# Performance work log

Hardware: AMD Instinct MI355X
Metric: run time of the kernel (lower is better)

The kernel has to match this reference:

```python
"""Hybrid decoder trunk: DEPTH layers of a single pre-norm mixer sub-layer with three parallel
causal token mixers (xLSTM mLSTM, FoX forgetting attention, multi-scale causal pooling), merged by
per-channel sigmoid gates (Griffin-style), followed by one output projection and a residual add.
A final RMSNorm closes the trunk.

Input  x: (BATCH, SEQ, D_MODEL) float32
Output  : (BATCH, SEQ, D_MODEL)
"""
import jax, jax.numpy as jnp
from jax import lax
import numpy as np

D_MODEL = 1024
BATCH = 2
SEQ = 8192
DEPTH = 2

ML_HEADS = 4
ML_WIDTH = D_MODEL
ML_HEAD_DIM = ML_WIDTH // ML_HEADS
ML_CHUNK = 64
CONV_WIDTH = 4
FOX_HEADS = 8
FOX_WIDTH = D_MODEL
FOX_HEAD_DIM = FOX_WIDTH // FOX_HEADS
Q_BLOCK = 128
POOL_GROUPS = 4
POOL_WIDTH = D_MODEL
POOL_GROUP_DIM = POOL_WIDTH // POOL_GROUPS
POOL_WINDOWS = (2, 4, 8, 16)
N_BRANCH = 3
EPS = 1e-6

SPLIT_SIZES = ((ML_WIDTH,) * 5 + (ML_HEADS,) * 2 + (FOX_WIDTH,) * 4 + (FOX_HEADS,)
               + (POOL_WIDTH,) * 2 + (N_BRANCH * D_MODEL,))
N_IN = sum(SPLIT_SIZES)
SPLIT_POINTS = tuple(np.cumsum(SPLIT_SIZES)[:-1].tolist())


def rmsnorm(x, g):
    xf = x.astype(jnp.float32)
    r = lax.rsqrt(jnp.mean(xf * xf, axis=-1, keepdims=True) + EPS)
    return (xf * r).astype(x.dtype) * g


def causal_depthwise_conv(x, w):
    K = w.shape[0]
    S = x.shape[1]
    xp = jnp.pad(x, ((0, 0), (K - 1, 0), (0, 0)))
    out = xp[:, 0:S] * w[0]
    for kk in range(1, K):
        out = out + xp[:, kk:kk + S] * w[kk]
    return out


def mlstm_chunkwise(q, k, v, i_pre, f_pre):
    """Stabilised mLSTM, chunkwise-parallel. q,k,v: (B,S,H,dh); i_pre,f_pre: (B,S,H).
    Returns h: (B,S,H,dh) float32 (before output gate)."""
    B, S, H, dh = q.shape
    L = ML_CHUNK
    nc = S // L
    q = q.astype(jnp.float32) * (dh ** -0.5)
    k = k.astype(jnp.float32)
    v = v.astype(jnp.float32)
    log_f = jax.nn.log_sigmoid(f_pre.astype(jnp.float32))
    i_g = i_pre.astype(jnp.float32)

    def to_chunks(a):
        a = a.reshape((B, nc, L, H) + a.shape[3:])
        return jnp.moveaxis(a, (1, 3), (0, 2))

    tri = jnp.tril(jnp.ones((L, L), dtype=bool))

    def step(carry, inp):
        C, n, m = carry
        qc, kc, vc, ic, fc = inp
        b = jnp.cumsum(fc, axis=-1)
        D = b[..., :, None] - b[..., None, :] + ic[..., None, :]
        D = jnp.where(tri, D, -jnp.inf)
        inter = b + m[..., None]
        m_t = jnp.maximum(inter, jnp.max(D, axis=-1))
        w_inter = jnp.exp(inter - m_t)
        P = jnp.exp(D - m_t[..., None]) * jnp.einsum('bhtd,bhsd->bhts', qc, kc)
        num = (w_inter[..., None] * jnp.einsum('bhvk,bhtk->bhtv', C, qc)
               + jnp.einsum('bhts,bhsv->bhtv', P, vc))
        den = w_inter * jnp.einsum('bhk,bhtk->bht', n, qc) + jnp.sum(P, axis=-1)
        h = num / jnp.maximum(jnp.abs(den), jnp.exp(-m_t))[..., None]
        bL = b[..., -1]
        dec = bL[..., None] - b + ic
        m_new = jnp.maximum(bL + m, jnp.max(dec, axis=-1))
        w_s = jnp.exp(dec - m_new[..., None])
        w_old = jnp.exp(bL + m - m_new)
        C_new = w_old[..., None, None] * C + jnp.einsum('bhsv,bhsk->bhvk', vc * w_s[..., None], kc)
        n_new = w_old[..., None] * n + jnp.einsum('bhs,bhsk->bhk', w_s, kc)
        return (C_new, n_new, m_new), h

    init = (jnp.zeros((B, H, dh, dh), jnp.float32),
            jnp.zeros((B, H, dh), jnp.float32),
            jnp.zeros((B, H), jnp.float32))
    _, hs = lax.scan(step, init, (to_chunks(q), to_chunks(k), to_chunks(v),
                                  to_chunks(i_g), to_chunks(log_f)))
    hs = jnp.moveaxis(hs, (0, 2), (1, 3))
    return hs.reshape(B, S, H, dh)


def forgetting_attention(q, k, v, f_pre):
    """FoX causal softmax attention with cumulative log-forget bias, swept in 128-query blocks.
    q,k,v: (B,S,H,dh); f_pre: (B,S,H). Returns (B,S,H,dh)."""
    B, S, H, dh = q.shape
    scale = dh ** -0.5
    q = jnp.moveaxis(q, 2, 1)
    k = jnp.moveaxis(k, 2, 1)
    v = jnp.moveaxis(v, 2, 1)
    F = jnp.moveaxis(jnp.cumsum(jax.nn.log_sigmoid(f_pre.astype(jnp.float32)), axis=1), 2, 1)
    k_pos = jnp.arange(S)

    def block(i):
        start = i * Q_BLOCK
        qb = lax.dynamic_slice_in_dim(q, start, Q_BLOCK, axis=2)
        Fb = lax.dynamic_slice_in_dim(F, start, Q_BLOCK, axis=2)
        s = (jnp.einsum('bhqd,bhkd->bhqk', qb, k).astype(jnp.float32) * scale
             + Fb[..., :, None] - F[..., None, :])
        q_pos = start + jnp.arange(Q_BLOCK)
        s = jnp.where(k_pos[None, :] <= q_pos[:, None], s, -jnp.inf)
        p = jax.nn.softmax(s, axis=-1).astype(v.dtype)
        return jnp.einsum('bhqk,bhkd->bhqd', p, v)

    out = lax.map(block, jnp.arange(S // Q_BLOCK))
    out = jnp.moveaxis(out, 0, 2).reshape(B, H, S, dh)
    return jnp.moveaxis(out, 1, 2)


def multiscale_pool(u, pool_w, pool_scale):
    """Causal multi-scale pooling: group g averages a trailing window POOL_WINDOWS[g]
    (cumulative-sum form) minus the token itself, then a per-group linear map and a
    per-channel scale. u: (B,S,POOL_WIDTH)."""
    B, S, W = u.shape
    uf = u.astype(jnp.float32)
    cs = jnp.concatenate([jnp.zeros((B, 1, W), jnp.float32), jnp.cumsum(uf, axis=1)], axis=1)
    cs = cs.reshape(B, S + 1, POOL_GROUPS, POOL_GROUP_DIM)
    ug = uf.reshape(B, S, POOL_GROUPS, POOL_GROUP_DIM)
    t = jnp.arange(S)[:, None]
    win = jnp.array(POOL_WINDOWS, dtype=jnp.int32)[None, :]
    lo = jnp.maximum(t + 1 - win, 0)
    g_idx = jnp.arange(POOL_GROUPS)[None, :]
    win_sum = cs[:, 1:] - cs[:, lo, g_idx]
    cnt = jnp.minimum(t + 1, win).astype(jnp.float32)
    d = win_sum / cnt[None, :, :, None] - ug
    y = jnp.einsum('bsgc,gcd->bsgd', d, pool_w.astype(jnp.float32)).reshape(B, S, W)
    return (y * pool_scale).astype(u.dtype)


def hybrid_layer(x, norm_g, w_in, conv_w, ml_bi, ml_bf, ml_norm_g, fox_bf,
                 pool_w, pool_scale, w_branch, w_out):
    B, S, _ = x.shape
    h = rmsnorm(x, norm_g)
    proj = jnp.einsum('bsd,dn->bsn', h, w_in)
    (aq, ak, av, ao, az, ai, af, bq, bk, bv, bz, bf, cu, cz, gates) = jnp.split(proj, SPLIT_POINTS, axis=-1)

    qk = jax.nn.silu(causal_depthwise_conv(jnp.concatenate([aq, ak], axis=-1), conv_w))
    aq, ak = jnp.split(qk, 2, axis=-1)
    hA = mlstm_chunkwise(aq.reshape(B, S, ML_HEADS, ML_HEAD_DIM),
                         ak.reshape(B, S, ML_HEADS, ML_HEAD_DIM),
                         av.reshape(B, S, ML_HEADS, ML_HEAD_DIM),
                         ai + ml_bi, af + ml_bf)
    hA = hA * lax.rsqrt(jnp.mean(hA * hA, axis=-1, keepdims=True) + EPS)
    yA = (hA.reshape(B, S, ML_WIDTH).astype(x.dtype) * ml_norm_g
          * jax.nn.sigmoid(ao) * jax.nn.silu(az))

    hB = forgetting_attention(bq.reshape(B, S, FOX_HEADS, FOX_HEAD_DIM),
                              bk.reshape(B, S, FOX_HEADS, FOX_HEAD_DIM),
                              bv.reshape(B, S, FOX_HEADS, FOX_HEAD_DIM),
                              bf + fox_bf)
    yB = hB.reshape(B, S, FOX_WIDTH) * jax.nn.silu(bz)

    yC = multiscale_pool(cu, pool_w, pool_scale) * jax.nn.silu(cz)

    ys = jnp.stack([yA, yB, yC], axis=2)
    yb = jnp.einsum('bsnw,nwd->bsnd', ys, w_branch)
    g = jax.nn.sigmoid(gates.reshape(B, S, N_BRANCH, D_MODEL))
    merged = jnp.sum(g * yb, axis=2)
    return x + jnp.einsum('bsd,de->bse', merged, w_out)


def setup_inputs(seed: int = 0) -> dict:
    key = jax.random.key(seed)
    ks = jax.random.split(key, 16)
    f32 = jnp.float32
    nrm = lambda k, shape: jax.random.normal(k, shape, f32)
    x = nrm(ks[0], (BATCH, SEQ, D_MODEL))
    norm_g = 1.0 + 0.02 * nrm(ks[1], (DEPTH, D_MODEL))
    w_in = nrm(ks[2], (DEPTH, D_MODEL, N_IN)) * D_MODEL ** -0.5
    conv_w = nrm(ks[3], (DEPTH, CONV_WIDTH, 2 * ML_WIDTH)) * CONV_WIDTH ** -0.5
    ml_bi = 0.1 * nrm(ks[4], (DEPTH, ML_HEADS))
    ml_bf = jnp.linspace(3.0, 6.0, ML_HEADS, dtype=f32)[None, :] + 0.1 * nrm(ks[5], (DEPTH, ML_HEADS))
    ml_norm_g = 1.0 + 0.02 * nrm(ks[6], (DEPTH, ML_WIDTH))
    fox_bf = jnp.linspace(0.0, 4.0, FOX_HEADS, dtype=f32)[None, :] + 0.1 * nrm(ks[7], (DEPTH, FOX_HEADS))
    pool_w = nrm(ks[8], (DEPTH, POOL_GROUPS, POOL_GROUP_DIM, POOL_GROUP_DIM)) * POOL_GROUP_DIM ** -0.5
    pool_scale = 1.0 + 0.02 * nrm(ks[9], (DEPTH, POOL_WIDTH))
    w_branch = nrm(ks[10], (DEPTH, N_BRANCH, ML_WIDTH, D_MODEL)) * ML_WIDTH ** -0.5
    w_out = nrm(ks[11], (DEPTH, D_MODEL, D_MODEL)) * D_MODEL ** -0.5
    final_g = 1.0 + 0.02 * nrm(ks[12], (D_MODEL,))
    return {"x": x, "norm_g": norm_g, "w_in": w_in, "conv_w": conv_w, "ml_bi": ml_bi,
            "ml_bf": ml_bf, "ml_norm_g": ml_norm_g, "fox_bf": fox_bf, "pool_w": pool_w,
            "pool_scale": pool_scale, "w_branch": w_branch, "w_out": w_out, "final_g": final_g}


def reference(x, norm_g, w_in, conv_w, ml_bi, ml_bf, ml_norm_g, fox_bf,
              pool_w, pool_scale, w_branch, w_out, final_g):
    for l in range(DEPTH):
        x = hybrid_layer(x, norm_g[l], w_in[l], conv_w[l], ml_bi[l], ml_bf[l], ml_norm_g[l],
                         fox_bf[l], pool_w[l], pool_scale[l], w_branch[l], w_out[l])
    return rmsnorm(x, final_g)
```

## Files before the change

### kernel.hip

```cpp
#include <hip/hip_runtime.h>
#include <hip/hip_cooperative_groups.h>
#include <cstdio>
#include <cstdint>
namespace cg = cooperative_groups;

#ifndef MK_MULTI
#define MK_MULTI 0
#endif

namespace pg8 {
#define PG8_LAS __attribute__((address_space(3)))
typedef unsigned short bf16_t;
typedef short bf16x8 __attribute__((ext_vector_type(8)));
typedef float f32x4 __attribute__((ext_vector_type(4)));
typedef unsigned u32x4 __attribute__((ext_vector_type(4)));
constexpr int BM = 256, BK = 64, HALF = 128, HTB = HALF * BK * 2  , STAGE_BYTES = 8 * HTB, NXCD = 8, WGM = 8;

__host__ __device__ __forceinline__ int lds_byte(int r, int c) { const int st = (r >> 4) * 2 + (c >> 5), rr = r & 15, cc = c & 31, ob = rr * 64 + cc * 2; return st * 1024 + (ob ^ (((ob >> 9) & 1) << 5)); }
__host__ __device__ __forceinline__ void stage_rc(int b, int& R, int& C) { const int st = b / 1024, sb = b % 1024, swz = sb ^ (((sb >> 9) & 1) << 5); R = (st >> 1) * 16 + swz / 64; C = (st & 1) * 32 + (swz % 64) / 2; }
__host__ __device__ __forceinline__ int perm32(int rho) { const int n = rho >> 4, i = rho & 15; return 8 * (i >> 2) + 4 * n + (i & 3); }

struct Unit { int pm, pn, z; };
struct Gemm { const bf16_t* A; const bf16_t* Bt; int lda, ldb, K; };

// ... 490 lines not shown
#pragma unroll 2
        for (int i = 0; i < 16; ++i) { Mrun = fmaxf(Mrun, As[tid * 16 + i]); Ms[tid * 16 + i] = Mrun; }
        __syncthreads();
        if ((tid & 31) == 31) sm[32 + (tid >> 5)] = Mrun;
        __syncthreads();
        const float Mend = sm[32 + (tid >> 5)];
        float* A2 = (float*)(ws + OFF_A2) + (size_t)bx * S + tid * 16; float* M2 = (float*)(ws + OFF_M2) + (size_t)bx * S + tid * 16;
        float* EM = (float*)(ws + OFF_EM) + (size_t)bx * S + tid * 16; float* WK = (float*)(ws + OFF_WK) + (size_t)bx * S + tid * 16;
#pragma unroll 2
        for (int i = 0; i < 16; ++i) { const float av = As[tid * 16 + i], Mv = Ms[tid * 16 + i], F = Fs[tid * 16 + i];
            A2[i] = av * LOG2E; M2[i] = Mv * LOG2E; EM[i] = expf(-(F + Mv)); WK[i] = expf(av - Mend); }
        float* MP = (float*)(ws + OFF_MP2) + bx * 32;
        if (tid == 0) MP[0] = 0.f;
        if (tid < 16) MP[tid + 1] = sm[32 + tid] * LOG2E;
        __syncthreads();
    } else if (bx < 24) {
        const int bh = bx - 8, b = bh >> 3, h = bh & 7; const float bfv = a.in[7][l * 8 + h];
        float run = 0.f;
#pragma unroll 2
        for (int i = 0; i < 16; ++i) { const size_t row = (size_t)b * S + tid * 16 + i; run += logsig(gates[row * 16 + 8 + h] + bfv); Fs[tid * 16 + i] = run; }
        const float pre = block_excl_scan_add(run, sm, tid);
        float* F2 = (float*)(ws + OFF_F2) + (size_t)bh * S + tid * 16;
#pragma unroll 2
        for (int i = 0; i < 16; ++i) F2[i] = (Fs[tid * 16 + i] + pre) * LOG2E;
        __syncthreads();
    }
}

__device__ __forceinline__ void phase_conv(const Args& a, int l, LAS unsigned char* lds, int tid) {
    const bool dry = PROBE_RPT ? (a.dry != 0) : false;
    unsigned char* ws = a.ws;
    const float* cw = a.in[3] + (size_t)l * 4 * 2048;
    const bf16_t* halo = (const bf16_t*)(ws + OFF_HALO);
    const float* WK = (const float*)(ws + OFF_WK);
    LAS float* raw = (LAS float*)lds;
    LAS float* tb = raw + 67 * 65 + 3;
    const int r = tid >> 3, c8 = (tid & 7) * 8;
    u32x4 pv = (u32x4){0u, 0u, 0u, 0u}, ph = (u32x4){0u, 0u, 0u, 0u};
    auto issue = [&](int it) {
        const int tt = it >> 5, cs = it & 31;
        const bf16_t* pl = (const bf16_t*)(ws + (size_t)((cs >= 16) ? 4 : 3) * PLANE);
        pv = *(const u32x4*)(pl + (size_t)(tt * 64 + r) * 1024 + (cs & 15) * 64 + c8);
        if (tid < 24 && (tt & 127) != 0) ph = *(const u32x4*)(halo + ((size_t)(tt - 1) * 3 + (tid >> 3)) * 2048 + cs * 64 + c8);
        else ph = (u32x4){0u, 0u, 0u, 0u};
    };
    if (blockIdx.x < 256 * 32) issue(blockIdx.x);
    for (int it = blockIdx.x; it < 256 * 32; it += gridDim.x) {
        const int tt = it >> 5, cs = it & 31;
        const bool isk = cs >= 16;
        bf16_t* pl = (bf16_t*)(ws + (size_t)(isk ? 4 : 3) * PLANE);
        const int c0 = (cs & 15) * 64;
        { const u32x4 v = pv; LAS float* d = raw + (r + 3) * 65 + c8;
          d[0] = bflo(v.x); d[1] = bfhi(v.x); d[2] = bflo(v.y); d[3] = bfhi(v.y); d[4] = bflo(v.z); d[5] = bfhi(v.z); d[6] = bflo(v.w); d[7] = bfhi(v.w); }
        if (tid < 24) { const u32x4 v = ph; LAS float* d = raw + (tid >> 3) * 65 + c8;
            d[0] = bflo(v.x); d[1] = bfhi(v.x); d[2] = bflo(v.y); d[3] = bfhi(v.y); d[4] = bflo(v.z); d[5] = bfhi(v.z); d[6] = bflo(v.w); d[7] = bfhi(v.w); }
        __syncthreads();
        if (it + (int)gridDim.x < 256 * 32) issue(it + gridDim.x);
        float o[8];
        { const int gc = cs * 64 + c8;
#pragma unroll
          for (int j = 0; j < 8; ++j) { float s = 0.f;
#pragma unroll
              for (int kk = 0; kk < 4; ++kk) s += cw[kk * 2048 + gc + j] * raw[(r + kk) * 65 + c8 + j];
              o[j] = silu(s); } }
        if (!isk) {
#pragma unroll
            for (int j = 0; j < 8; ++j) o[j] *= 0.0625f;
        }
        { u32x4 w; w.x = pk2(o[0], o[1]); w.y = pk2(o[2], o[3]); w.z = pk2(o[4], o[5]); w.w = pk2(o[6], o[7]);
          if (!dry) *(u32x4*)(pl + (size_t)(tt * 64 + r) * 1024 + c0 + c8) = w; }
        if (isk) {
            const int b = tt >> 7, t0 = (tt & 127) * 64, hh = c0 >> 8;
            const float wk = WK[(size_t)(b * 4 + hh) * S + t0 + r];
#pragma unroll
            for (int j = 0; j < 8; ++j) tb[(c8 + j) * 65 + r] = o[j] * wk;
            __syncthreads();
            const int c = tid >> 3, t8 = (tid & 7) * 8;
            float v[8];
#pragma unroll
            for (int j = 0; j < 8; ++j) v[j] = tb[c * 65 + t8 + j];
            u32x4 w; w.x = pk2(v[0], v[1]); w.y = pk2(v[2], v[3]); w.z = pk2(v[4], v[5]); w.w = pk2(v[6], v[7]);
            if (!dry) *(u32x4*)((bf16_t*)(ws + 11 * PLANE) + (size_t)(b * 1024 + c0 + c) * 8192 + t0 + t8) = w;
        }
        __syncthreads();
    }
    {
        LAS unsigned* smx = (LAS unsigned*)lds;
        if (tid < 16) smx[tid] = 0u;
        __syncthreads();
        const int wid = tid >> 6, lane = tid & 63;
        const bf16_t* bk = (const bf16_t*)(ws + 8 * PLANE);
        float m0 = 0.f, m1 = 0.f;
        for (int rowb_ = blockIdx.x * 8 + wid; rowb_ < M; rowb_ += gridDim.x * 32) {
          u32x4 kv[4][2];
#pragma unroll
          for (int u = 0; u < 4; ++u) { const int row = rowb_ + u * gridDim.x * 8; if (row < M) { kv[u][0] = *(const u32x4*)(bk + (size_t)row * 1024 + lane * 16); kv[u][1] = *(const u32x4*)(bk + (size_t)row * 1024 + lane * 16 + 8); } else { kv[u][0] = (u32x4){0u,0u,0u,0u}; kv[u][1] = (u32x4){0u,0u,0u,0u}; } }
#pragma unroll
          for (int u = 0; u < 4; ++u) {
            const int row = rowb_ + u * gridDim.x * 8; if (row >= M) continue;
            const u32x4 v0 = kv[u][0], v1 = kv[u][1];
            float s = bflo(v0.x) * bflo(v0.x) + bfhi(v0.x) * bfhi(v0.x) + bflo(v0.y) * bflo(v0.y) + bfhi(v0.y) * bfhi(v0.y) + bflo(v0.z) * bflo(v0.z) + bfhi(v0.z) * bfhi(v0.z) + bflo(v0.w) * bflo(v0.w) + bfhi(v0.w) * bfhi(v0.w)
                    + bflo(v1.x) * bflo(v1.x) + bfhi(v1.x) * bfhi(v1.x) + bflo(v1.y) * bflo(v1.y) + bfhi(v1.y) * bfhi(v1.y) + bflo(v1.z) * bflo(v1.z) + bfhi(v1.z) * bfhi(v1.z) + bflo(v1.w) * bflo(v1.w) + bfhi(v1.w) * bfhi(v1.w);
            s += __shfl_xor(s, 1); s += __shfl_xor(s, 2); s += __shfl_xor(s, 4);
            if (row < S) m0 = fmaxf(m0, s); else m1 = fmaxf(m1, s);
          }
        }
        if ((lane & 7) == 0) { __hip_atomic_fetch_max((unsigned*)(smx + (lane >> 3)), __float_as_uint(m0), __ATOMIC_RELAXED, __HIP_MEMORY_SCOPE_WORKGROUP); __hip_atomic_fetch_max((unsigned*)(smx + 8 + (lane >> 3)), __float_as_uint(m1), __ATOMIC_RELAXED, __HIP_MEMORY_SCOPE_WORKGROUP); }
        __syncthreads();
        if (tid < 16) __hip_atomic_fetch_max((unsigned*)(ws + OFF_KN2) + tid, smx[tid], __ATOMIC_RELAXED, __HIP_MEMORY_SCOPE_AGENT);
        __syncthreads();
    }
}

__device__ __forceinline__ void phase_statescan(const Args& a, int tid) {
    const bool dry = PROBE_RPT ? (a.dry != 0) : false;
    unsigned char* ws = a.ws;
    const float* MP = (const float*)(ws + OFF_MP2);
    bf16_t* Cst = (bf16_t*)(ws + OFF_CST);
    for (int grp = blockIdx.x * 512 + tid; grp < 8 * 16384; grp += gridDim.x * 512) {
        const int bh = grp >> 14, e = (grp & 16383) * 4;
        u32x2 dv[16];
#pragma unroll
        for (int c = 0; c < 16; ++c) dv[c] = *(const u32x2*)(Cst + ((size_t)(bh * 16 + c) * 65536 + e));
        float C0 = 0.f, C1 = 0.f, C2 = 0.f, C3 = 0.f;
#pragma unroll
        for (int c = 0; c < 16; ++c) {
            u32x2 w; w.x = pk2(C0, C1); w.y = pk2(C2, C3); if (!dry) *(u32x2*)(Cst + ((size_t)(bh * 16 + c) * 65536 + e)) = w;
            const float dec = exp2f(MP[bh * 32 + c] - MP[bh * 32 + c + 1]);
            C0 = dec * C0 + bflo(dv[c].x); C1 = dec * C1 + bfhi(dv[c].x); C2 = dec * C2 + bflo(dv[c].y); C3 = dec * C3 + bfhi(dv[c].y);
        }
    }
    const int wid = tid >> 6, lane = tid & 63;
    bf16_t* nst = (bf16_t*)(ws + OFF_NST);
    for (int gwv = blockIdx.x * 8 + wid; gwv < 2048; gwv += gridDim.x * 8) {
        const int bh = gwv >> 8, k = gwv & 255;
        const bf16_t* row = (const bf16_t*)(ws + 11 * PLANE) + (size_t)((bh >> 2) * 1024 + (bh & 3) * 256 + k) * 8192;
        float n = 0.f;
        u32x4 nv[16];
#pragma unroll
        for (int c = 0; c < 16; ++c) nv[c] = *(const u32x4*)(row + c * 512 + lane * 8);
#pragma unroll
        for (int c = 0; c < 16; ++c) {
            const u32x4 v = nv[c];
            float s = bflo(v.x) + bfhi(v.x) + bflo(v.y) + bfhi(v.y) + bflo(v.z) + bfhi(v.z) + bflo(v.w) + bfhi(v.w);
            s = wave_sum(s);
            if (lane == 0) nst[(size_t)(bh * 16 + c) * 256 + k] = (bf16_t)(pk2(n, n) & 0xffff);
            const float dec = exp2f(MP[bh * 32 + c] - MP[bh * 32 + c + 1]);
            n = dec * n + s;
        }
    }
}

#define MFMA32(a, b, c) __builtin_amdgcn_mfma_f32_32x32x16_bf16(a, b, c, 0, 0, 0)
template <int MODE>
__device__ __forceinline__ void attn_unit(const Args& a, int l, int b, int h, int qb, LAS unsigned char* lds, int tid, const bool dry = false) {
    constexpr int DH = MODE ? 256 : 128, KS = DH / 16, QROWS = MODE ? 128 : 256, VROWS = DH, KP = DH * 2 + 16, VP = 136;
    constexpr int KCH = 64 * DH / 8 / 512, VCH = VROWS * 8 / 512;
    unsigned char* ws = a.ws;
    const int wid = __builtin_amdgcn_readfirstlane(tid >> 6), lane = tid & 63, l32 = lane & 31, hi = lane >> 5;
    const int rg = MODE ? (wid & 3) : wid, vh = MODE ? (wid >> 2) : 0;
    const int q0 = qb * QROWS + rg * 32, tq = q0 + l32;
    const bf16_t* Qp = (const bf16_t*)(ws + (size_t)(MODE ? 3 : 7) * PLANE);
    const bf16_t* Kp = (const bf16_t*)(ws + (size_t)(MODE ? 4 : 8) * PLANE);
    const bf16_t* VTp = (const bf16_t*)(ws + (size_t)(MODE ? 5 : 9) * PLANE);
    const int bh = MODE ? (b * 4 + h) : (b * 8 + h);
    const float* biasG = MODE ? ((const float*)(ws + OFF_A2) + (size_t)bh * S) : ((const float*)(ws + OFF_F2) + (size_t)bh * S);
    LAS unsigned char* Ks = lds; LAS unsigned char* Vs = lds + 64 * KP; LAS float* biasK = (LAS float*)(lds + 64 * KP + VROWS * VP); LAS float* red = biasK + 64;

    bf16x8 qf[MODE ? 1 : KS];
    LAS unsigned char* Qs = lds + 64 * KP + VROWS * VP + 256 + 1024;
    if (MODE) {
        __syncthreads();
#pragma unroll
        for (int i = 0; i < 8; ++i) { const int q = tid + i * 512, r = q >> 5, cc = q & 31;
            *(LAS u32x4*)(Qs + r * KP + cc * 16) = *(const u32x4*)(Qp + (size_t)(b * S + qb * QROWS + r) * 1024 + h * DH + cc * 8); }
        __syncthreads();
    } else {
#pragma unroll
        for (int ks = 0; ks < KS; ++ks) qf[ks] = *(const bf16x8*)(Qp + (size_t)(b * S + tq) * 1024 + h * DH + ks * 16 + hi * 8);
    }
#define QF(ks) (MODE ? *(const LAS bf16x8*)(Qs + (rg * 32 + l32) * KP + ((ks) * 16 + hi * 8) * 2) : qf[MODE ? 0 : (ks)])
    f32x16 O[4];
#pragma unroll
    for (int vb = 0; vb < 4; ++vb)
#pragma unroll
        for (int i = 0; i < 16; ++i) O[vb][i] = 0.f;
    float rowb = biasG[tq];
    float m_run = -INFINITY, l_run = 0.f, den_inter = 0.f, M2t = 0.f;
    int j0 = 0, j1 = qb * 4 + 3;
    if (MODE) {
        const int ch = qb >> 2; j0 = ch * 8; j1 = qb * 2 + 1;
        M2t = ((const float*)(ws + OFF_M2))[(size_t)bh * S + tq];
        const bf16_t* Cb = (const bf16_t*)(ws + OFF_CST) + (size_t)(bh * 16 + ch) * 65536;
#pragma unroll
        for (int vb = 0; vb < 4; ++vb)
#pragma unroll
            for (int ks = 0; ks < KS; ++ks) { const bf16x8 af = *(const bf16x8*)(Cb + (size_t)(vh * 128 + vb * 32 + l32) * 256 + ks * 16 + hi * 8); O[vb] = MFMA32(af, QF(ks), O[vb]); }
        f32x16 nacc;
#pragma unroll
        for (int i = 0; i < 16; ++i) nacc[i] = 0.f;
        const bf16_t* nb = (const bf16_t*)(ws + OFF_NST) + (size_t)(bh * 16 + ch) * 256;
#pragma unroll
        for (int ks = 0; ks < KS; ++ks) { bf16x8 af = *(const bf16x8*)(nb + ks * 16 + hi * 8); if (l32 != 0) af = (bf16x8){0, 0, 0, 0, 0, 0, 0, 0}; nacc = MFMA32(af, QF(ks), nacc); }
        const float nq = __shfl(nacc[0], l32);
        const float winter = exp2f(((const float*)(ws + OFF_MP2))[bh * 32 + ch] - M2t);
#pragma unroll
        for (int vb = 0; vb < 4; ++vb)
#pragma unroll
            for (int i = 0; i < 16; ++i) O[vb][i] *= winter;
        den_inter = winter * nq;
    }
    u32x4 kreg[KCH], vreg[VCH]; float breg = 0.f;
    auto gload = [&](int j) {
#pragma unroll
        for (int i = 0; i < KCH; ++i) { const int q = tid + i * 512, r = q / (DH / 8), cc = q % (DH / 8); kreg[i] = *(const u32x4*)(Kp + (size_t)(b * S + j * 64 + r) * 1024 + h * DH + cc * 8); }
#pragma unroll
        for (int i = 0; i < VCH; ++i) { const int q = tid + i * 512, r = q >> 3, cc = q & 7; vreg[i] = *(const u32x4*)(VTp + (size_t)(b * 1024 + h * DH + r) * 8192 + j * 64 + cc * 8); }
        if (tid < 64) breg = biasG[j * 64 + tid];
    };
    float Bt = 0.f;
    LAS int* flags = (LAS int*)red;
    if (!MODE) {
        float qs = 0.f;
#pragma unroll
        for (int ks = 0; ks < (MODE ? 1 : KS); ++ks)
#pragma unroll
            for (int e = 0; e < 8; ++e) { const float f = bf2f((unsigned short)qf[ks][e]); qs += f * f; }
        qs += __shfl_xor(qs, 32);
        const float kn2 = __uint_as_float(((const unsigned*)(ws + OFF_KN2))[bh]);
        Bt = sqrtf(qs * kn2) * 1.01f + rowb;
        gload(j1);
    }
    const int ntile = j1 - j0 + 1;
    for (int jt = 0; jt < ntile; ++jt) {
        const int j = MODE ? (j0 + jt) : (j1 - jt);
        __syncthreads();
        if (!MODE && jt > 0) { const int any = flags[0] | flags[1] | flags[2] | flags[3] | flags[4] | flags[5] | flags[6] | flags[7]; if (!any) break; }
        if (MODE) gload(j);
#pragma unroll
        for (int i = 0; i < KCH; ++i) { const int q = tid + i * 512, r = q / (DH / 8), cc = q % (DH / 8); *(LAS u32x4*)(Ks + r * KP + cc * 16) = kreg[i]; }
#pragma unroll
        for (int i = 0; i < VCH; ++i) { const int q = tid + i * 512, r = q >> 3, cc = q & 7; *(LAS u32x2*)(Vs + r * VP + cc * 16) = (u32x2){vreg[i].x, vreg[i].y}; *(LAS u32x2*)(Vs + r * VP + cc * 16 + 8) = (u32x2){vreg[i].z, vreg[i].w}; }
        if (tid < 64) biasK[tid] = breg;
        __syncthreads();
        if (!MODE && j > 0) gload(j - 1);
        if (j * 64 <= q0 + 31) {
            bf16x8 pb[2][2];
            const bool diag = (j * 64 + 63 > q0);
            if (MODE) {
                float ls = 0.f;
#pragma unroll
                for (int kb = 0; kb < 2; ++kb) {
                    f32x16 s1;
#pragma unroll
                    for (int i = 0; i < 16; ++i) s1[i] = 0.f;
#pragma unroll
                    for (int ks = 0; ks < KS; ++ks) { const bf16x8 af = *(const LAS bf16x8*)(Ks + (kb * 32 + l32) * KP + (ks * 16 + hi * 8) * 2); s1 = MFMA32(af, QF(ks), s1); }
#pragma unroll
                    for (int i4 = 0; i4 < 4; ++i4) { const f32x4 bk = *(const LAS f32x4*)(biasK + kb * 32 + 8 * i4 + 4 * hi);
#pragma unroll
                        for (int r = 0; r < 4; ++r) { const int i = i4 * 4 + r; const int key = j * 64 + kb * 32 + 8 * i4 + 4 * hi + r;
                            float w = exp2f(bk[r] - M2t); if (diag && key > tq) w = 0.f;
                            const float p = s1[i] * w; s1[i] = p; ls += p; } }
#pragma unroll
                    for (int jj = 0; jj < 2; ++jj) {
                        u32x4 w; w.x = pk2(s1[8 * jj + 0], s1[8 * jj + 1]); w.y = pk2(s1[8 * jj + 2], s1[8 * jj + 3]);
                        w.z = pk2(s1[8 * jj + 4], s1[8 * jj + 5]); w.w = pk2(s1[8 * jj + 6], s1[8 * jj + 7]);
                        pb[kb][jj] = __builtin_bit_cast(bf16x8, w);
                    }
                }
                l_run += ls;
            } else {
            f32x16 s[2];
#pragma unroll
            for (int kb = 0; kb < 2; ++kb) {
#pragma unroll
                for (int i4 = 0; i4 < 4; ++i4) { const f32x4 bk = *(const LAS f32x4*)(biasK + kb * 32 + 8 * i4 + 4 * hi);
#pragma unroll
                    for (int r = 0; r < 4; ++r) s[kb][i4 * 4 + r] = rowb - bk[r]; }
#pragma unroll
                for (int ks = 0; ks < KS; ++ks) { const bf16x8 af = *(const LAS bf16x8*)(Ks + (kb * 32 + l32) * KP + (ks * 16 + hi * 8) * 2); s[kb] = MFMA32(af, QF(ks), s[kb]); }
            }
            {
                if (diag) {
#pragma unroll
                    for (int kb = 0; kb < 2; ++kb)
#pragma unroll
                        for (int i = 0; i < 16; ++i) { const int key = j * 64 + kb * 32 + crow(i, hi); if (key > tq) s[kb][i] = -INFINITY; }
                }
                float mx = -INFINITY;
#pragma unroll
                for (int kb = 0; kb < 2; ++kb)
#pragma unroll
                    for (int i = 0; i < 16; ++i) mx = fmaxf(mx, s[kb][i]);
                mx = fmaxf(mx, __shfl_xor(mx, 32));
                const float m_new = fmaxf(m_run, mx);
                const float alpha = exp2f(m_run - m_new);
                float ls = 0.f;
#pragma unroll
                for (int kb = 0; kb < 2; ++kb)
#pragma unroll
                    for (int i = 0; i < 16; ++i) { const float p = exp2f(s[kb][i] - m_new); s[kb][i] = p; ls += p; }
                l_run = l_run * alpha + ls; m_run = m_new;
#pragma unroll
                for (int vb = 0; vb < 4; ++vb)
#pragma unroll
                    for (int i = 0; i < 16; ++i) O[vb][i] *= alpha;
            }
#pragma unroll
            for (int kb = 0; kb < 2; ++kb)
#pragma unroll
                for (int jj = 0; jj < 2; ++jj) {
                    u32x4 w; w.x = pk2(s[kb][8 * jj + 0], s[kb][8 * jj + 1]); w.y = pk2(s[kb][8 * jj + 2], s[kb][8 * jj + 3]);
                    w.z = pk2(s[kb][8 * jj + 4], s[kb][8 * jj + 5]); w.w = pk2(s[kb][8 * jj + 6], s[kb][8 * jj + 7]);
                    pb[kb][jj] = __builtin_bit_cast(bf16x8, w);
                }
            }
#pragma unroll
            for (int vb = 0; vb < 4; ++vb)
#pragma unroll
                for (int kb = 0; kb < 2; ++kb)
#pragma unroll
                    for (int jj = 0; jj < 2; ++jj) {
                        const LAS unsigned char* vp = Vs + (vh * 128 + vb * 32 + l32) * VP + (kb * 32 + 16 * jj + 4 * hi) * 2;
                        const u32x2 lo = *(const LAS u32x2*)vp, hi2 = *(const LAS u32x2*)(vp + 16);
                        const u32x4 w = (u32x4){lo.x, lo.y, hi2.x, hi2.y};
                        O[vb] = MFMA32(__builtin_bit_cast(bf16x8, w), pb[kb][jj], O[vb]);
                    }
        }
        if (!MODE && j > 0) {
            const float fk_last = biasG[(j - 1) * 64 + 63];
            const bool need = !((Bt - fk_last) - m_run < -160.f);
            const unsigned long long bal = __ballot(need);
            if (lane == 0) flags[wid] = (bal != 0ull) ? 1 : 0;
        }
    }
    const size_t rowoff = (size_t)(b * S + tq) * 1024;
    if (!MODE) {
        const float lt = l_run + __shfl_xor(l_run, 32);
        const float inv = 1.f / lt;
        bf16_t* bz = (bf16_t*)(ws + 1 * PLANE) + rowoff + h * 128;
#pragma unroll
        for (int vb = 0; vb < 4; ++vb)
#pragma unroll
            for (int i4 = 0; i4 < 4; ++i4) {
                bf16_t* p = bz + vb * 32 + 8 * i4 + 4 * hi;
                const u32x2 z = *(const u32x2*)p;
                u32x2 w; w.x = pk2(O[vb][i4 * 4 + 0] * inv * silu(bflo(z.x)), O[vb][i4 * 4 + 1] * inv * silu(bfhi(z.x)));
                w.y = pk2(O[vb][i4 * 4 + 2] * inv * silu(bflo(z.y)), O[vb][i4 * 4 + 3] * inv * silu(bfhi(z.y)));
                if (!dry) *(u32x2*)p = w;
            }
    } else {
        const float den = l_run + __shfl_xor(l_run, 32) + den_inter;
        const float em = ((const float*)(ws + OFF_EM))[(size_t)bh * S + tq];
        const float invd = 1.f / fmaxf(fabsf(den), em);
        float ssq = 0.f;
#pragma unroll
        for (int vb = 0; vb < 4; ++vb)
#pragma unroll
            for (int i = 0; i < 16; ++i) { O[vb][i] *= invd; ssq += O[vb][i] * O[vb][i]; }
        ssq += __shfl_xor(ssq, 32);
        if (hi == 0) red[(vh * 4 + rg) * 32 + l32] = ssq;
        __syncthreads();
        const float tot = red[rg * 32 + l32] + red[(4 + rg) * 32 + l32];
        const float rs = rsqrtf(tot * (1.f / 256.f) + EPS);
        const float* ng = a.in[6] + (size_t)l * D + h * 256 + vh * 128;
        bf16_t* az = (bf16_t*)(ws) + rowoff + h * 256 + vh * 128;
        const bf16_t* ao = (const bf16_t*)(ws + 6 * PLANE) + rowoff + h * 256 + vh * 128;
#pragma unroll
        for (int vb = 0; vb < 4; ++vb)
#pragma unroll
            for (int i4 = 0; i4 < 4; ++i4) {
                const int v = vb * 32 + 8 * i4 + 4 * hi;
                const u32x2 z = *(const u32x2*)(az + v), o = *(const u32x2*)(ao + v);
                const f32x4 g = *(const f32x4*)(ng + v);
                u32x2 w;
                w.x = pk2(O[vb][i4 * 4 + 0] * rs * g[0] * sigm(bflo(o.x)) * silu(bflo(z.x)), O[vb][i4 * 4 + 1] * rs * g[1] * sigm(bfhi(o.x)) * silu(bfhi(z.x)));
                w.y = pk2(O[vb][i4 * 4 + 2] * rs * g[2] * sigm(bflo(o.y)) * silu(bflo(z.y)), O[vb][i4 * 4 + 3] * rs * g[3] * sigm(bfhi(o.y)) * silu(bfhi(z.y)));
                if (!dry) *(u32x2*)(az + v) = w;
            }
    }
}

__device__ __forceinline__ void phase_attn(const Args& a, int l, LAS unsigned char* lds, int tid, const bool dry = false) {
    LAS int* slot = (LAS int*)(lds + LDS_BYTES - 16);
    unsigned* ctr = (unsigned*)(a.ws + OFF_QCTR) + (dry ? 2 : 0);
    if ((ATTNMASK & 1) && (!dry || (PROBE_DRYMASK & 1))) {
        for (;;) {
            __syncthreads();
            if (tid == 0) *slot = (int)__hip_atomic_fetch_add(ctr, 1u, __ATOMIC_RELAXED, __HIP_MEMORY_SCOPE_AGENT);
            __syncthreads();
            const int idx = *slot;
            if (idx >= 512) break;
            const int h = 7 - (idx >> 6), r = idx & 63;
            attn_unit<0>(a, l, r & 1, h, 31 - (r >> 1), lds, tid, dry);
        }
    }
    __syncthreads();
    if ((ATTNMASK & 2) && (!dry || (PROBE_DRYMASK & 2))) {
        int t2 = tid; asm volatile("" : "+v"(t2));
        for (;;) {
            __syncthreads();
            if (t2 == 0) *slot = (int)__hip_atomic_fetch_add(ctr + 1, 1u, __ATOMIC_RELAXED, __HIP_MEMORY_SCOPE_AGENT);
            __syncthreads();
            const int idx = *slot;
            if (idx >= 512) break;
            const int qm = 3 - (idx >> 7), r = idx & 127, bh = r & 7, ch = r >> 3;
            attn_unit<1>(a, l, bh >> 2, bh & 3, ch * 4 + qm, lds, t2, dry);
        }
    }
    __syncthreads();
}

__device__ __forceinline__ void phase_pool(const Args& a, int tid) {
    const bool dry = PROBE_RPT ? (a.dry != 0) : false;
    unsigned char* ws = a.ws;
    const bf16_t* cu = (const bf16_t*)(ws + 3 * PLANE); bf16_t* cz = (bf16_t*)(ws + 2 * PLANE);
    for (int idx = blockIdx.x * 512 + tid; idx < (M / 4) * 128; idx += gridDim.x * 512) {
        const int r0 = (idx >> 7) * 4, c = (idx & 127) * 8, g = c >> 8, W = 2 << g, t0 = r0 & 8191;
        u32x4 xv[19], zv[4];
#pragma unroll
        for (int i = 0; i < 19; ++i) { const int dt = i - 15; xv[i] = (dt >= 1 - W && t0 + dt >= 0) ? *(const u32x4*)(cu + (size_t)(r0 + dt) * 1024 + c) : (u32x4){0u, 0u, 0u, 0u}; }
#pragma unroll
        for (int q = 0; q < 4; ++q) zv[q] = *(const u32x4*)(cz + (size_t)(r0 + q) * 1024 + c);
#pragma unroll
        for (int q = 0; q < 4; ++q) {
            const int t = t0 + q, cnt = (t + 1 < W) ? t + 1 : W;
            float s[8];
#pragma unroll
            for (int j = 0; j < 8; ++j) s[j] = 0.f;
#pragma unroll
            for (int k = 0; k < 16; ++k) { if (k < cnt) { const u32x4 v = xv[15 + q - k];
                s[0] += bflo(v.x); s[1] += bfhi(v.x); s[2] += bflo(v.y); s[3] += bfhi(v.y); s[4] += bflo(v.z); s[5] += bfhi(v.z); s[6] += bflo(v.w); s[7] += bfhi(v.w); } }
            const float ic = 1.f / (float)cnt;
            const u32x4 cv = xv[15 + q], z = zv[q];
            const float cur[8] = {bflo(cv.x), bfhi(cv.x), bflo(cv.y), bfhi(cv.y), bflo(cv.z), bfhi(cv.z), bflo(cv.w), bfhi(cv.w)};
            const float zf[8] = {bflo(z.x), bfhi(z.x), bflo(z.y), bfhi(z.y), bflo(z.z), bfhi(z.z), bflo(z.w), bfhi(z.w)};
            float o[8];
#pragma unroll
            for (int j = 0; j < 8; ++j) o[j] = (s[j] * ic - cur[j]) * silu(zf[j]);
            u32x4 w; w.x = pk2(o[0], o[1]); w.y = pk2(o[2], o[3]); w.z = pk2(o[4], o[5]); w.w = pk2(o[6], o[7]);
            if (!dry) *(u32x4*)(cz + (size_t)(r0 + q) * 1024 + c) = w;
        }
    }
}

__device__ __forceinline__ void phase_final(const Args& a, int tid) {
    const float* fg = a.in[12]; float* out = a.out;
    const int wid = tid >> 6, lane = tid & 63;
    f32x4 gg[4];
#pragma unroll
    for (int j = 0; j < 4; ++j) gg[j] = *(const f32x4*)(fg + j * 256 + lane * 4);
    for (int row = blockIdx.x * 8 + wid; row < M; row += gridDim.x * 8) {
        f32x4 xv[4]; float ss = 0.f;
#pragma unroll
        for (int j = 0; j < 4; ++j) { xv[j] = *(const f32x4*)(out + (size_t)row * D + j * 256 + lane * 4); ss += xv[j][0] * xv[j][0] + xv[j][1] * xv[j][1] + xv[j][2] * xv[j][2] + xv[j][3] * xv[j][3]; }
        ss = wave_sum(ss);
        const float r = rsqrtf(ss * (1.f / 1024.f) + EPS);
#pragma unroll
        for (int j = 0; j < 4; ++j) *(f32x4*)(out + (size_t)row * D + j * 256 + lane * 4) = (xv[j] * r) * gg[j];
    }
}

__global__ void __launch_bounds__(512) mega(Args a0) {
    extern __shared__ __attribute__((aligned(16))) unsigned char lds_raw[];
    LAS unsigned char* lds = (LAS unsigned char*)lds_raw;
    for (int ph = a0.ph_lo; ph < a0.ph_hi; ++ph) {
        Args a = a0; asm volatile("" : "+s"(a.ws), "+s"(a.out));
        unsigned char* ws = a.ws; int G = gridDim.x, cb = blockIdx.x; asm volatile("" : "+s"(G), "+s"(cb));
        int tid = threadIdx.x; asm volatile("" : "+v"(tid));
        const int l = ph / 10, k = (ph == 20) ? 10 : ph % 10;
        if (k == 0 && (PHMASK & 1)) phase_prep(a, l, lds, tid);
        else if (k == 1 && (PHMASK >> 1 & 1)) {
            phase_scans(a, l, lds, tid);
            pg8::Gemm g{(const bf16_t*)(ws + 10 * PLANE), (const bf16_t*)(ws + OFF_WT1), 1024, 1024, 1024};
            SchedStd Sd; Sd.init(64, 36, G, cb, 1024, 1024);
            EpiG1 E{ws};
            pg8::gemm_phase<EpiG1, SchedStd, true, true>(lds, g, Sd, E, tid);
        }
        else if (k == 2 && (PHMASK >> 2 & 1)) phase_conv(a, l, lds, tid);
        else if (k == 3 && (PHMASK >> 3 & 1)) {
            pg8::Gemm g{(const bf16_t*)(ws + 5 * PLANE), (const bf16_t*)(ws + 11 * PLANE), 8192, 8192, 512};
            SchedA1 Sd{G, cb};
            EpiPlain E{(bf16_t*)(ws + OFF_CST), 256, (size_t)65536, 0};
            pg8::gemm_phase<EpiPlain, SchedA1, true, true>(lds, g, Sd, E, tid);
        }
        else if (k == 4 && (PHMASK >> 4 & 1)) phase_statescan(a, tid);
        else if (k == 5 && (PHMASK >> 5 & 1)) phase_attn(a, l, lds, tid, PROBE_RPT ? (a.dry != 0) : false);
        else if (k == 6 && (PHMASK >> 6 & 1)) {
            pg8::Gemm g{(const bf16_t*)(ws + 10 * PLANE), (const bf16_t*)(ws + OFF_WT1B), 1024, 1024, 1024};
            SchedStd Sd; Sd.init(64, 20, G, cb, 1024, 1024);
            EpiPlain E{(bf16_t*)(ws + 2 * PLANE), 1024, (size_t)0, 1};
            pg8::gemm_phase<EpiPlain, SchedStd, true, true>(lds, g, Sd, E, tid);
        }
        else if (k == 7 && (PHMASK >> 7 & 1)) phase_pool(a, tid);
        else if (k == 8 && (PHMASK >> 8 & 1)) {
            pg8::Gemm g{(const bf16_t*)(ws), (const bf16_t*)(ws + OFF_WT2), 1024, 1024, 1024};
            SchedG2 Sd{G, cb};
            EpiG2 E{(const bf16_t*)(ws + 4 * PLANE), (bf16_t*)(ws + 7 * PLANE), (bf16_t*)(ws + 9 * PLANE)};
            pg8::gemm_phase<EpiG2, SchedG2, true, true>(lds, g, Sd, E, tid);
        }
        else if (k == 9 && (PHMASK >> 9 & 1)) {
            pg8::Gemm g{(const bf16_t*)(ws + 9 * PLANE), (const bf16_t*)(ws + OFF_WT3), 1024, 1024, 1024};
            SchedStd Sd; Sd.init(64, 4, G, cb, 1024, 1024);
            EpiG3 E{(l == 0) ? a.in[0] : a.out, a.out};
            pg8::gemm_phase<EpiG3, SchedStd, true, true>(lds, g, Sd, E, tid);
        }
        else if (k == 10 && (PHMASK >> 10 & 1)) phase_final(a, tid);
        if (ph + 1 < a0.ph_hi) { __syncthreads(); cg::this_grid().sync(); }
    }
}

extern "C" void kernel_launch(void* const* d_in, const int* in_sizes, int n_in, void* d_out, int out_size, void* d_ws, size_t ws_size, hipStream_t stream) {
    static int grid_blocks = 0;
    if (!grid_blocks) {
        hipFuncSetAttribute((const void*)mega, hipFuncAttributeMaxDynamicSharedMemorySize, LDS_BYTES);
        int dev = 0, cus = 0, per_cu = 0;
        hipGetDevice(&dev);
        hipDeviceGetAttribute(&cus, hipDeviceAttributeMultiprocessorCount, dev);
        hipOccupancyMaxActiveBlocksPerMultiprocessor(&per_cu, mega, 512, LDS_BYTES);
        if (per_cu < 1) per_cu = 1;
        grid_blocks = cus * per_cu; if (grid_blocks > 256) grid_blocks = 256;
    }
    if (ws_size < OFF_END) { fprintf(stderr, "workspace too small: %zu < %zu\n", ws_size, (size_t)OFF_END); return; }
    Args a{};
    for (int i = 0; i < 13; ++i) a.in[i] = (const float*)d_in[i];
    a.out = (float*)d_out; a.ws = (unsigned char*)d_ws;
#if MK_MULTI
    for (int ph = 0; ph < NPH; ++ph) {
        const int k = (ph == 20) ? 10 : ph % 10;
        const int reps = ((PROBE_RPT >> k) & 1) ? 2 : 1;
        for (int rep = 0; rep < reps; ++rep) { a.ph_lo = ph; a.ph_hi = ph + 1; a.dry = (reps == 2 && rep == 0) ? 1 : 0;
            hipLaunchKernelGGL(mega, dim3(grid_blocks), dim3(512), LDS_BYTES, stream, a); }
    }
// ... 8 lines not shown
```

Measured before the change: 2.935 ms.

## Double-buffer FoX attention K/V tiles in LDS and stage mLSTM state loads

Switches the FoX attention path to a double-buffered LDS K/V layout. The next tile is written to the alternate buffer while the current one is consumed, so there is one barrier per tile instead of two. The V layout is repadded and interleaved so each MFMA operand is a single 16-byte LDS read instead of two 8-byte reads. In mLSTM mode, the inter-chunk state matrix is staged through LDS and the normaliser dot product is done with scalar FMAs instead of a masked MFMA. The change also uses raw exp2 intrinsics and skips O rescaling when alpha is 1 across the wave. The cost is more LDS use, which may reduce occupancy, and more complex early-exit and synchronisation logic.

```diff
diff --git a/kernel.hip b/kernel.hip
--- a/kernel.hip
+++ b/kernel.hip
@@ -666,10 +666,13 @@
 }
 
 #define MFMA32(a, b, c) __builtin_amdgcn_mfma_f32_32x32x16_bf16(a, b, c, 0, 0, 0)
+#define EXP2RAW(x) __builtin_amdgcn_exp2f(x)
 template <int MODE>
 __device__ __forceinline__ void attn_unit(const Args& a, int l, int b, int h, int qb, LAS unsigned char* lds, int tid, const bool dry = false) {
-    constexpr int DH = MODE ? 256 : 128, KS = DH / 16, QROWS = MODE ? 128 : 256, VROWS = DH, KP = DH * 2 + 16, VP = 136;
+    constexpr int DH = MODE ? 256 : 128, KS = DH / 16, QROWS = MODE ? 128 : 256, VROWS = DH, KP = DH * 2 + 16, VP = 144;
     constexpr int KCH = 64 * DH / 8 / 512, VCH = VROWS * 8 / 512;
+    constexpr int KBYTES = 64 * KP, VBYTES = VROWS * VP, BUF = KBYTES + VBYTES + 256;
+    constexpr int NBUF = MODE ? 1 : 2;
     unsigned char* ws = a.ws;
     const int wid = __builtin_amdgcn_readfirstlane(tid >> 6), lane = tid & 63, l32 = lane & 31, hi = lane >> 5;
     const int rg = MODE ? (wid & 3) : wid, vh = MODE ? (wid >> 2) : 0;
@@ -679,16 +682,16 @@
     const bf16_t* VTp = (const bf16_t*)(ws + (size_t)(MODE ? 5 : 9) * PLANE);
     const int bh = MODE ? (b * 4 + h) : (b * 8 + h);
     const float* biasG = MODE ? ((const float*)(ws + OFF_A2) + (size_t)bh * S) : ((const float*)(ws + OFF_F2) + (size_t)bh * S);
-    LAS unsigned char* Ks = lds; LAS unsigned char* Vs = lds + 64 * KP; LAS float* biasK = (LAS float*)(lds + 64 * KP + VROWS * VP); LAS float* red = biasK + 64;
+    LAS float* red = (LAS float*)(lds + NBUF * BUF);
+    LAS unsigned char* Qs = lds + NBUF * BUF + 1024;
+    LAS int* flags = (LAS int*)red;
 
     bf16x8 qf[MODE ? 1 : KS];
-    LAS unsigned char* Qs = lds + 64 * KP + VROWS * VP + 256 + 1024;
     if (MODE) {
         __syncthreads();
 #pragma unroll
         for (int i = 0; i < 8; ++i) { const int q = tid + i * 512, r = q >> 5, cc = q & 31;
             *(LAS u32x4*)(Qs + r * KP + cc * 16) = *(const u32x4*)(Qp + (size_t)(b * S + qb * QROWS + r) * 1024 + h * DH + cc * 8); }
-        __syncthreads();
     } else {
 #pragma unroll
         for (int ks = 0; ks < KS; ++ks) qf[ks] = *(const bf16x8*)(Qp + (size_t)(b * S + tq) * 1024 + h * DH + ks * 16 + hi * 8);
@@ -699,41 +702,65 @@
     for (int vb = 0; vb < 4; ++vb)
 #pragma unroll
         for (int i = 0; i < 16; ++i) O[vb][i] = 0.f;
-    float rowb = biasG[tq];
+    const float rowb = biasG[tq];
     float m_run = -INFINITY, l_run = 0.f, den_inter = 0.f, M2t = 0.f;
     int j0 = 0, j1 = qb * 4 + 3;
+    u32x4 kreg[KCH], vreg[VCH]; float breg = 0.f;
+    auto gloadK = [&](int j) {
+#pragma unroll
+        for (int i = 0; i < KCH; ++i) { const int q = tid + i * 512, r = q / (DH / 8), cc = q % (DH / 8); kreg[i] = *(const u32x4*)(Kp + (size_t)(b * S + j * 64 + r) * 1024 + h * DH + cc * 8); }
+    };
+    auto gloadV = [&](int j) {
+#pragma unroll
+        for (int i = 0; i < VCH; ++i) { const int q = tid + i * 512, r = q >> 3, cc = q & 7; vreg[i] = *(const u32x4*)(VTp + (size_t)(b * 1024 + h * DH + r) * 8192 + j * 64 + cc * 8); }
+        if (tid < 64) breg = biasG[j * 64 + tid];
+    };
+    auto gload = [&](int j) { gloadK(j); gloadV(j); };
+    auto lwrite = [&](LAS unsigned char* bufp) {
+#pragma unroll
+        for (int i = 0; i < KCH; ++i) { const int q = tid + i * 512, r = q / (DH / 8), cc = q % (DH / 8); *(LAS u32x4*)(bufp + r * KP + cc * 16) = kreg[i]; }
+#pragma unroll
+        for (int i = 0; i < VCH; ++i) { const int q = tid + i * 512, r = q >> 3, cc = q & 7; LAS unsigned char* vp = bufp + KBYTES + r * VP + (cc >> 1) * 32 + (cc & 1) * 8;
+            *(LAS u32x2*)vp = (u32x2){vreg[i].x, vreg[i].y}; *(LAS u32x2*)(vp + 16) = (u32x2){vreg[i].z, vreg[i].w}; }
+        if (tid < 64) ((LAS float*)(bufp + KBYTES + VBYTES))[tid] = breg;
+    };
     if (MODE) {
         const int ch = qb >> 2; j0 = ch * 8; j1 = qb * 2 + 1;
         M2t = ((const float*)(ws + OFF_M2))[(size_t)bh * S + tq];
         const bf16_t* Cb = (const bf16_t*)(ws + OFF_CST) + (size_t)(bh * 16 + ch) * 65536;
-#pragma unroll
-        for (int vb = 0; vb < 4; ++vb)
-#pragma unroll
-            for (int ks = 0; ks < KS; ++ks) { const bf16x8 af = *(const bf16x8*)(Cb + (size_t)(vh * 128 + vb * 32 + l32) * 256 + ks * 16 + hi * 8); O[vb] = MFMA32(af, QF(ks), O[vb]); }
-        f32x16 nacc;
-#pragma unroll
-        for (int i = 0; i < 16; ++i) nacc[i] = 0.f;
-        const bf16_t* nb = (const bf16_t*)(ws + OFF_NST) + (size_t)(bh * 16 + ch) * 256;
-#pragma unroll
-        for (int ks = 0; ks < KS; ++ks) { bf16x8 af = *(const bf16x8*)(nb + ks * 16 + hi * 8); if (l32 != 0) af = (bf16x8){0, 0, 0, 0, 0, 0, 0, 0}; nacc = MFMA32(af, QF(ks), nacc); }
-        const float nq = __shfl(nacc[0], l32);
-        const float winter = exp2f(((const float*)(ws + OFF_MP2))[bh * 32 + ch] - M2t);
+        if (tid < 32) ((LAS u32x4*)red)[tid] = *(const u32x4*)((const bf16_t*)(ws + OFF_NST) + (size_t)(bh * 16 + ch) * 256 + tid * 8);
+#pragma unroll 1
+        for (int half = 0; half < 2; ++half)
+#pragma unroll
+        for (int cl = 0; cl < 2; ++cl) {
+            const int ci = half * 2 + cl;
+#pragma unroll
+            for (int i = 0; i < KCH; ++i) { const int q = tid + i * 512, r = q >> 5, cc = q & 31; kreg[i] = *(const u32x4*)(Cb + (size_t)(ci * 64 + r) * 256 + cc * 8); }
+            __syncthreads();
+#pragma unroll
+            for (int i = 0; i < KCH; ++i) { const int q = tid + i * 512, r = q >> 5, cc = q & 31; *(LAS u32x4*)(lds + r * KP + cc * 16) = kreg[i]; }
+            __syncthreads();
+            if (vh == half) {
+#pragma unroll
+                for (int vbl = 0; vbl < 2; ++vbl)
+#pragma unroll
+                    for (int ks = 0; ks < KS; ++ks) { const bf16x8 af = *(const LAS bf16x8*)(lds + (vbl * 32 + l32) * KP + (ks * 16 + hi * 8) * 2); O[cl * 2 + vbl] = MFMA32(af, QF(ks), O[cl * 2 + vbl]); }
+            }
+        }
+        float nq = 0.f;
+#pragma unroll
+        for (int ks = 0; ks < KS; ++ks) { const bf16x8 qv = QF(ks); const u32x4 nv = *(const LAS u32x4*)((LAS unsigned char*)red + (ks * 16 + hi * 8) * 2);
+            nq += bf2f((unsigned short)qv[0]) * bflo(nv.x) + bf2f((unsigned short)qv[1]) * bfhi(nv.x) + bf2f((unsigned short)qv[2]) * bflo(nv.y) + bf2f((unsigned short)qv[3]) * bfhi(nv.y)
+                + bf2f((unsigned short)qv[4]) * bflo(nv.z) + bf2f((unsigned short)qv[5]) * bfhi(nv.z) + bf2f((unsigned short)qv[6]) * bflo(nv.w) + bf2f((unsigned short)qv[7]) * bfhi(nv.w); }
+        nq += __shfl_xor(nq, 32);
+        const float winter = EXP2RAW(((const float*)(ws + OFF_MP2))[bh * 32 + ch] - M2t);
 #pragma unroll
         for (int vb = 0; vb < 4; ++vb)
 #pragma unroll
             for (int i = 0; i < 16; ++i) O[vb][i] *= winter;
         den_inter = winter * nq;
     }
-    u32x4 kreg[KCH], vreg[VCH]; float breg = 0.f;
-    auto gload = [&](int j) {
-#pragma unroll
-        for (int i = 0; i < KCH; ++i) { const int q = tid + i * 512, r = q / (DH / 8), cc = q % (DH / 8); kreg[i] = *(const u32x4*)(Kp + (size_t)(b * S + j * 64 + r) * 1024 + h * DH + cc * 8); }
-#pragma unroll
-        for (int i = 0; i < VCH; ++i) { const int q = tid + i * 512, r = q >> 3, cc = q & 7; vreg[i] = *(const u32x4*)(VTp + (size_t)(b * 1024 + h * DH + r) * 8192 + j * 64 + cc * 8); }
-        if (tid < 64) breg = biasG[j * 64 + tid];
-    };
     float Bt = 0.f;
-    LAS int* flags = (LAS int*)red;
     if (!MODE) {
         float qs = 0.f;
 #pragma unroll
@@ -743,21 +770,17 @@
         qs += __shfl_xor(qs, 32);
         const float kn2 = __uint_as_float(((const unsigned*)(ws + OFF_KN2))[bh]);
         Bt = sqrtf(qs * kn2) * 1.01f + rowb;
-        gload(j1);
     }
     const int ntile = j1 - j0 + 1;
+    gload(MODE ? j0 : j1);
+    __syncthreads();
+    lwrite(lds);
+    __syncthreads();
+    if (!MODE && ntile > 1) gload(j1 - 1);
     for (int jt = 0; jt < ntile; ++jt) {
         const int j = MODE ? (j0 + jt) : (j1 - jt);
-        __syncthreads();
-        if (!MODE && jt > 0) { const int any = flags[0] | flags[1] | flags[2] | flags[3] | flags[4] | flags[5] | flags[6] | flags[7]; if (!any) break; }
-        if (MODE) gload(j);
-#pragma unroll
-        for (int i = 0; i < KCH; ++i) { const int q = tid + i * 512, r = q / (DH / 8), cc = q % (DH / 8); *(LAS u32x4*)(Ks + r * KP + cc * 16) = kreg[i]; }
-#pragma unroll
-        for (int i = 0; i < VCH; ++i) { const int q = tid + i * 512, r = q >> 3, cc = q & 7; *(LAS u32x2*)(Vs + r * VP + cc * 16) = (u32x2){vreg[i].x, vreg[i].y}; *(LAS u32x2*)(Vs + r * VP + cc * 16 + 8) = (u32x2){vreg[i].z, vreg[i].w}; }
-        if (tid < 64) biasK[tid] = breg;
-        __syncthreads();
-        if (!MODE && j > 0) gload(j - 1);
+        LAS unsigned char* cur = lds + (MODE ? 0 : (jt & 1) * BUF);
+        LAS unsigned char* Ks = cur; LAS unsigned char* Vs = cur + KBYTES; LAS float* biasK = (LAS float*)(cur + KBYTES + VBYTES);
         if (j * 64 <= q0 + 31) {
             bf16x8 pb[2][2];
             const bool diag = (j * 64 + 63 > q0);
@@ -768,13 +791,15 @@
                     f32x16 s1;
 #pragma unroll
                     for (int i = 0; i < 16; ++i) s1[i] = 0.f;
-#pragma unroll
-                    for (int ks = 0; ks < KS; ++ks) { const bf16x8 af = *(const LAS bf16x8*)(Ks + (kb * 32 + l32) * KP + (ks * 16 + hi * 8) * 2); s1 = MFMA32(af, QF(ks), s1); }
+                    int zo = 0; asm volatile("" : "+v"(zo));
+                    const LAS unsigned char* qrow = Qs + (rg * 32 + l32) * KP + hi * 16 + zo;
+#pragma unroll
+                    for (int ks = 0; ks < KS; ++ks) { const bf16x8 af = *(const LAS bf16x8*)(Ks + (kb * 32 + l32) * KP + (ks * 16 + hi * 8) * 2); s1 = MFMA32(af, *(const LAS bf16x8*)(qrow + ks * 32), s1); }
 #pragma unroll
                     for (int i4 = 0; i4 < 4; ++i4) { const f32x4 bk = *(const LAS f32x4*)(biasK + kb * 32 + 8 * i4 + 4 * hi);
 #pragma unroll
                         for (int r = 0; r < 4; ++r) { const int i = i4 * 4 + r; const int key = j * 64 + kb * 32 + 8 * i4 + 4 * hi + r;
-                            float w = exp2f(bk[r] - M2t); if (diag && key > tq) w = 0.f;
+                            float w = EXP2RAW(bk[r] - M2t); if (diag && key > tq) w = 0.f;
                             const float p = s1[i] * w; s1[i] = p; ls += p; } }
 #pragma unroll
                     for (int jj = 0; jj < 2; ++jj) {
@@ -785,17 +810,16 @@
                 }
                 l_run += ls;
             } else {
-            f32x16 s[2];
-#pragma unroll
-            for (int kb = 0; kb < 2; ++kb) {
-#pragma unroll
-                for (int i4 = 0; i4 < 4; ++i4) { const f32x4 bk = *(const LAS f32x4*)(biasK + kb * 32 + 8 * i4 + 4 * hi);
-#pragma unroll
-                    for (int r = 0; r < 4; ++r) s[kb][i4 * 4 + r] = rowb - bk[r]; }
-#pragma unroll
-                for (int ks = 0; ks < KS; ++ks) { const bf16x8 af = *(const LAS bf16x8*)(Ks + (kb * 32 + l32) * KP + (ks * 16 + hi * 8) * 2); s[kb] = MFMA32(af, QF(ks), s[kb]); }
-            }
-            {
+                f32x16 s[2];
+#pragma unroll
+                for (int kb = 0; kb < 2; ++kb) {
+#pragma unroll
+                    for (int i4 = 0; i4 < 4; ++i4) { const f32x4 bk = *(const LAS f32x4*)(biasK + kb * 32 + 8 * i4 + 4 * hi);
+#pragma unroll
+                        for (int r = 0; r < 4; ++r) s[kb][i4 * 4 + r] = rowb - bk[r]; }
+#pragma unroll
+                    for (int ks = 0; ks < KS; ++ks) { const bf16x8 af = *(const LAS bf16x8*)(Ks + (kb * 32 + l32) * KP + (ks * 16 + hi * 8) * 2); s[kb] = MFMA32(af, qf[MODE ? 0 : ks], s[kb]); }
+                }
                 if (diag) {
 #pragma unroll
                     for (int kb = 0; kb < 2; ++kb)
@@ -809,44 +833,55 @@
                     for (int i = 0; i < 16; ++i) mx = fmaxf(mx, s[kb][i]);
                 mx = fmaxf(mx, __shfl_xor(mx, 32));
                 const float m_new = fmaxf(m_run, mx);
-                const float alpha = exp2f(m_run - m_new);
+                const float alpha = EXP2RAW(m_run - m_new);
                 float ls = 0.f;
 #pragma unroll
                 for (int kb = 0; kb < 2; ++kb)
 #pragma unroll
-                    for (int i = 0; i < 16; ++i) { const float p = exp2f(s[kb][i] - m_new); s[kb][i] = p; ls += p; }
+                    for (int i = 0; i < 16; ++i) { const float p = EXP2RAW(s[kb][i] - m_new); s[kb][i] = p; ls += p; }
                 l_run = l_run * alpha + ls; m_run = m_new;
-#pragma unroll
-                for (int vb = 0; vb < 4; ++vb)
-#pragma unroll
-                    for (int i = 0; i < 16; ++i) O[vb][i] *= alpha;
+                if (__ballot(alpha != 1.f) != 0ull) {
+#pragma unroll
+                    for (int vb = 0; vb < 4; ++vb)
+#pragma unroll
+                        for (int i = 0; i < 16; ++i) O[vb][i] *= alpha;
+                }
+#pragma unroll
+                for (int kb = 0; kb < 2; ++kb)
+#pragma unroll
+                    for (int jj = 0; jj < 2; ++jj) {
+                        u32x4 w; w.x = pk2(s[kb][8 * jj + 0], s[kb][8 * jj + 1]); w.y = pk2(s[kb][8 * jj + 2], s[kb][8 * jj + 3]);
+                        w.z = pk2(s[kb][8 * jj + 4], s[kb][8 * jj + 5]); w.w = pk2(s[kb][8 * jj + 6], s[kb][8 * jj + 7]);
+                        pb[kb][jj] = __builtin_bit_cast(bf16x8, w);
+                    }
             }
 #pragma unroll
-            for (int kb = 0; kb < 2; ++kb)
-#pragma unroll
-                for (int jj = 0; jj < 2; ++jj) {
-                    u32x4 w; w.x = pk2(s[kb][8 * jj + 0], s[kb][8 * jj + 1]); w.y = pk2(s[kb][8 * jj + 2], s[kb][8 * jj + 3]);
-                    w.z = pk2(s[kb][8 * jj + 4], s[kb][8 * jj + 5]); w.w = pk2(s[kb][8 * jj + 6], s[kb][8 * jj + 7]);
-                    pb[kb][jj] = __builtin_bit_cast(bf16x8, w);
-                }
+            for (int vb = 0; vb < 4; ++vb)
+#pragma unroll
+                for (int kb = 0; kb < 2; ++kb)
+#pragma unroll
+                    for (int jj = 0; jj < 2; ++jj) {
+                        const bf16x8 af = *(const LAS bf16x8*)(Vs + (vh * 128 + vb * 32 + l32) * VP + (kb * 2 + jj) * 32 + hi * 16);
+                        O[vb] = MFMA32(af, pb[kb][jj], O[vb]);
+                    }
+        }
+        if (jt + 1 < ntile) {
+            if (!MODE) {
+                const float fk_last = biasG[(j - 1) * 64 + 63];
+                const bool need = !((Bt - fk_last) - m_run < -160.f);
+                const unsigned long long bal = __ballot(need);
+                if (lane == 0) flags[wid] = (bal != 0ull) ? 1 : 0;
+                lwrite(lds + ((jt + 1) & 1) * BUF);
+                __syncthreads();
+                const int any = flags[0] | flags[1] | flags[2] | flags[3] | flags[4] | flags[5] | flags[6] | flags[7];
+                if (!any) break;
+                if (jt + 2 < ntile) gload(j - 2);
+            } else {
+                gload(j + 1);
+                __syncthreads();
+                lwrite(lds);
+                __syncthreads();
             }
-#pragma unroll
-            for (int vb = 0; vb < 4; ++vb)
-#pragma unroll
-                for (int kb = 0; kb < 2; ++kb)
-#pragma unroll
-                    for (int jj = 0; jj < 2; ++jj) {
-                        const LAS unsigned char* vp = Vs + (vh * 128 + vb * 32 + l32) * VP + (kb * 32 + 16 * jj + 4 * hi) * 2;
-                        const u32x2 lo = *(const LAS u32x2*)vp, hi2 = *(const LAS u32x2*)(vp + 16);
-                        const u32x4 w = (u32x4){lo.x, lo.y, hi2.x, hi2.y};
-                        O[vb] = MFMA32(__builtin_bit_cast(bf16x8, w), pb[kb][jj], O[vb]);
-                    }
-        }
-        if (!MODE && j > 0) {
-            const float fk_last = biasG[(j - 1) * 64 + 63];
-            const bool need = !((Bt - fk_last) - m_run < -160.f);
-            const unsigned long long bal = __ballot(need);
-            if (lane == 0) flags[wid] = (bal != 0ull) ? 1 : 0;
         }
     }
     const size_t rowoff = (size_t)(b * S + tq) * 1024;
@@ -894,6 +929,7 @@
                 if (!dry) *(u32x2*)(az + v) = w;
             }
     }
+#undef QF
 }
 
 __device__ __forceinline__ void phase_attn(const Args& a, int l, LAS unsigned char* lds, int tid, const bool dry = false) {
```

Result: faster. 2.820 ms (-3.9%).
